# Kernel optimization log

Measured on AMD Instinct MI355X. Metric: run time of the kernel, lower is better.

Reference implementation:

```python
import jax, jax.numpy as jnp
from jax import lax

D_MODEL = 2048
BATCH = 16
SEQ = 256
DEPTH = 4
DEC_BATCH = 2
DEC_SEQ = 1024
PAST_LEN = 256

GRID_W = 64
N_MIXERS = 4
Q_BLOCK = 128
ROPE_BASE = 10000.0
LN_EPS = 1e-5
RMS_EPS = 1e-6
NEG_INF = -1e30
DEEPNORM_ALPHA = (2 * DEPTH) ** 0.25
DEEPNORM_BETA = (8 * DEPTH) ** -0.25

MLA_HEADS = 16
MLA_Q_LORA = 512
MLA_KV_LORA = 512
MLA_NOPE = 128
MLA_ROPE = 64
MLA_V = 128
MLA_SCALE = (MLA_NOPE + MLA_ROPE) ** -0.5

GQA_HEADS = 32
GQA_KV_HEADS = 8
GQA_HEAD_DIM = 64
WINDOW = 128
BAND_BLOCK = 128
GQA_SCALE = GQA_HEAD_DIM ** -0.5

FNET_GROUPS = 4
FNET_GROUP_DIM = D_MODEL // FNET_GROUPS

CONV_WIDTH = 3

PEER_HEADS = 8
PEER_N_KEYS = 128
PEER_N_EXPERTS = PEER_N_KEYS * PEER_N_KEYS
PEER_QUERY_DIM = 256
PEER_HALF = PEER_QUERY_DIM // 2
PEER_TOPK = 16
TOKEN_BLOCK = 128


def layer_norm(x, g, b):
    xf = x.astype(jnp.float32)
    mu = xf.mean(-1, keepdims=True)
    var = jnp.square(xf - mu).mean(-1, keepdims=True)
    return ((xf - mu) * lax.rsqrt(var + LN_EPS) * g.astype(jnp.float32) + b.astype(jnp.float32)).astype(x.dtype)


def rms_norm(x, g):
    xf = x.astype(jnp.float32)
    return (xf * lax.rsqrt(jnp.square(xf).mean(-1, keepdims=True) + RMS_EPS) * g.astype(jnp.float32)).astype(x.dtype)


def ada_modulation(cond, w, b):
    return jnp.split(jax.nn.silu(cond) @ w + b, 6, axis=-1)


def modulate(x, shift, scale):
    return x * (1 + scale[:, None, :]) + shift[:, None, :]


def post_norm(x, delta, gate, g, b):
    return layer_norm(DEEPNORM_ALPHA * x + gate[:, None, :] * delta, g, b)


def axial_rope(x):
    T, R = x.shape[1], x.shape[-1]
    rows = T // GRID_W
    row_id = jnp.repeat(jnp.arange(rows), GRID_W)
    col_id = jnp.tile(jnp.arange(GRID_W), rows)
    half = R // 2
    quarter = half // 2
    inv_freq = ROPE_BASE ** (-jnp.arange(quarter, dtype=jnp.float32) / quarter)

    def rot(xa, pos):
        ang = pos.astype(jnp.float32)[:, None] * inv_freq[None, :]
        cos = jnp.cos(ang)[None, :, None, :]
        sin = jnp.sin(ang)[None, :, None, :]
        x1, x2 = xa[..., :quarter], xa[..., quarter:]
        return jnp.concatenate([x1 * cos - x2 * sin, x1 * sin + x2 * cos], -1)

    xf = x.astype(jnp.float32)
    return jnp.concatenate([rot(xf[..., :half], row_id), rot(xf[..., half:], col_id)], -1).astype(x.dtype)


def block_attention(q, k, v, scale, sink=None):
    B, T, H, dq = q.shape
    Hk, dv = k.shape[2], v.shape[-1]
    G = H // Hk
    nb = T // Q_BLOCK
    qb = q.reshape(B, nb, Q_BLOCK, Hk, G, dq).transpose(1, 0, 2, 3, 4, 5)

    def one_block(qi):
        s = jnp.einsum('bqkgd,bskd->bkgqs', qi, k, preferred_element_type=jnp.float32) * scale
        if sink is not None:
            s_sink = jnp.broadcast_to(sink.reshape(Hk, G)[None, :, :, None, None].astype(jnp.float32), s.shape[:-1] + (1,))
            p = jax.nn.softmax(jnp.concatenate([s, s_sink], -1), axis=-1)[..., :-1]
        else:
            p = jax.nn.softmax(s, axis=-1)
        return jnp.einsum('bkgqs,bskd->bqkgd', p.astype(v.dtype), v)

    o = lax.map(one_block, qb)
    return o.transpose(1, 0, 2, 3, 4, 5).reshape(B, T, H, dv)


def banded_window_attention(q, k, v, k_ctx, v_ctx, sink, scale):
    B, T, H, d = q.shape
    Hk = k.shape[2]
    G = H // Hk
    bb = BAND_BLOCK
    nb = T // bb
    qb = q.reshape(B, nb, bb, Hk, G, d).transpose(1, 0, 2, 3, 4, 5)
    pad = ((0, 0), (bb, bb), (0, 0), (0, 0))
    kp = jnp.pad(k, pad).reshape(B, nb + 2, bb, Hk, d)
    vp = jnp.pad(v, pad).reshape(B, nb + 2, bb, Hk, d)
    kband = jnp.concatenate([kp[:, :-2], kp[:, 1:-1], kp[:, 2:]], axis=2).transpose(1, 0, 2, 3, 4)
    vband = jnp.concatenate([vp[:, :-2], vp[:, 1:-1], vp[:, 2:]], axis=2).transpose(1, 0, 2, 3, 4)
    blk = jnp.arange(nb)
    q_pos = blk[:, None] * bb + jnp.arange(bb)[None, :]
    k_pos = (blk[:, None] - 1) * bb + jnp.arange(3 * bb)[None, :]
    valid = ((jnp.abs(q_pos[:, :, None] - k_pos[:, None, :]) <= WINDOW)
             & (k_pos[:, None, :] >= 0) & (k_pos[:, None, :] < T))
    sink_l = sink.reshape(Hk, G)[None, :, :, None, None].astype(jnp.float32)
    n_band = 3 * bb

    def one_block(args):
        qi, kb, vb, ok = args
        s_band = jnp.einsum('bqkgd,bskd->bkgqs', qi, kb, preferred_element_type=jnp.float32) * scale
        s_band = jnp.where(ok[None, None, None], s_band, NEG_INF)
        s_ctx = jnp.einsum('bqkgd,bskd->bkgqs', qi, k_ctx, preferred_element_type=jnp.float32) * scale
        s_sink = jnp.broadcast_to(sink_l, s_band.shape[:-1] + (1,))
        p = jax.nn.softmax(jnp.concatenate([s_band, s_ctx, s_sink], -1), axis=-1).astype(v.dtype)
        return (jnp.einsum('bkgqs,bskd->bqkgd', p[..., :n_band], vb)
                + jnp.einsum('bkgqs,bskd->bqkgd', p[..., n_band:-1], v_ctx))

    o = lax.map(one_block, (qb, kband, vband, valid))
    return o.transpose(1, 0, 2, 3, 4, 5).reshape(B, T, H, d)


def mla_queries(u, w_dq, q_norm, w_uq):
    B, T, _ = u.shape
    q = (rms_norm(u @ w_dq, q_norm) @ w_uq).reshape(B, T, MLA_HEADS, MLA_NOPE + MLA_ROPE)
    return q[..., :MLA_NOPE], q[..., MLA_NOPE:]


def mla_compress(u, w_dkv, kv_norm):
    kv = u @ w_dkv
    return rms_norm(kv[..., :MLA_KV_LORA], kv_norm), kv[..., MLA_KV_LORA:]


def mla_attend(q_nope, q_rope, ckv, krope, w_uk, w_uv, w_o):
    B, S, _ = ckv.shape
    T = q_nope.shape[1]
    k_nope = (ckv @ w_uk).reshape(B, S, MLA_HEADS, MLA_NOPE)
    v = (ckv @ w_uv).reshape(B, S, MLA_HEADS, MLA_V)
    k = jnp.concatenate([k_nope, jnp.broadcast_to(krope[:, :, None, :], (B, S, MLA_HEADS, MLA_ROPE))], -1)
    q = jnp.concatenate([q_nope, q_rope], -1)
    o = block_attention(q, k, v, MLA_SCALE)
    return o.reshape(B, T, MLA_HEADS * MLA_V) @ w_o


def gqa_split(u, w_qkv):
    B, T, _ = u.shape
    qkv = u @ w_qkv
    nq = GQA_HEADS * GQA_HEAD_DIM
    nk = GQA_KV_HEADS * GQA_HEAD_DIM
    q = qkv[..., :nq].reshape(B, T, GQA_HEADS, GQA_HEAD_DIM)
    k = qkv[..., nq:nq + nk].reshape(B, T, GQA_KV_HEADS, GQA_HEAD_DIM)
    v = qkv[..., nq + nk:].reshape(B, T, GQA_KV_HEADS, GQA_HEAD_DIM)
    return q, k, v


def fourier_mix(u, w_out):
    B, T, D = u.shape
    ug = u.astype(jnp.float32).reshape(B, T, FNET_GROUPS, FNET_GROUP_DIM)
    f = jnp.fft.fftn(ug, axes=(1, 3), norm='ortho').real
    return f.reshape(B, T, D).astype(u.dtype) @ w_out


def short_conv_mix(u, w_in, conv_w, conv_b, w_out):
    D = u.shape[-1]
    b_gate, c_gate, h = jnp.split(u @ w_in, 3, axis=-1)
    z = c_gate * h
    conv = lax.conv_general_dilated(z, conv_w.reshape(CONV_WIDTH, 1, D).astype(z.dtype), window_strides=(1,),
                                    padding=((CONV_WIDTH // 2, CONV_WIDTH // 2),),
                                    dimension_numbers=('NWC', 'WIO', 'NWC'), feature_group_count=D)
    return (b_gate * (conv + conv_b)) @ w_out


def peer_ffn(u, w_q, sub_keys, exp_u, exp_v):
    B, T, D = u.shape
    N = B * T
    xt = u.reshape(N, D)
    q = (xt @ w_q).reshape(N, PEER_HEADS, 2, PEER_HALF)
    s = jnp.einsum('nhcd,hckd->nhck', q, sub_keys, preferred_element_type=jnp.float32)
    v1, i1 = lax.top_k(s[:, :, 0], PEER_TOPK)
    v2, i2 = lax.top_k(s[:, :, 1], PEER_TOPK)
    cand_s = (v1[..., :, None] + v2[..., None, :]).reshape(N, PEER_HEADS, PEER_TOPK * PEER_TOPK)
    cand_i = (i1[..., :, None] * PEER_N_KEYS + i2[..., None, :]).reshape(N, PEER_HEADS, PEER_TOPK * PEER_TOPK)
    top_s, pos = lax.top_k(cand_s, PEER_TOPK)
    idx = jnp.take_along_axis(cand_i, pos, axis=-1)
    gate = jax.nn.softmax(top_s, axis=-1)
    nb = N // TOKEN_BLOCK
    xb = xt.reshape(nb, TOKEN_BLOCK, D)
    ib = idx.reshape(nb, TOKEN_BLOCK, PEER_HEADS * PEER_TOPK)
    gb = gate.reshape(nb, TOKEN_BLOCK, PEER_HEADS * PEER_TOPK)

    def one_block(args):
        xi, ii, gi = args
        h = jnp.einsum('td,ted->te', xi, exp_u[ii], preferred_element_type=jnp.float32)
        a = (jax.nn.gelu(h, approximate=False) * gi).astype(xi.dtype)
        return jnp.einsum('te,ted->td', a, exp_v[ii])

    return lax.map(one_block, (xb, ib, gb)).reshape(B, T, D)


def setup_inputs(seed: int = 0) -> dict:
    key = jax.random.key(seed)
    ks = iter(jax.random.split(key, 40))
    f32 = jnp.float32
    D = D_MODEL

    def nrm(shape, scale):
        return jax.random.normal(next(ks), shape, f32) * scale

    inp = {}
    inp['x_prompt'] = nrm((BATCH, SEQ, D), 1.0)
    inp['x_sample'] = nrm((DEC_BATCH, DEC_SEQ, D), 1.0)
    inp['cache_l0_ckv'] = nrm((DEC_BATCH, PAST_LEN, MLA_KV_LORA), 1.0)
    inp['cache_l0_krope'] = nrm((DEC_BATCH, PAST_LEN, MLA_ROPE), 1.0)
    inp['cache_l1_k'] = nrm((DEC_BATCH, PAST_LEN, GQA_KV_HEADS, GQA_HEAD_DIM), 1.0)
    inp['cache_l1_v'] = nrm((DEC_BATCH, PAST_LEN, GQA_KV_HEADS, GQA_HEAD_DIM), 1.0)
    inp['c'] = nrm((DEC_BATCH, D), 1.0)
    inp['c_ctx'] = nrm((D,), 1.0)
    inp['ada_w'] = nrm((DEPTH, D, 6 * D), 0.5 * D ** -0.5)
    inp['ada_b'] = nrm((DEPTH, 6 * D), 0.01)
    inp['ln1_g'] = 1.0 + nrm((DEPTH, D), 0.01)
    inp['ln1_b'] = nrm((DEPTH, D), 0.01)
    inp['ln2_g'] = 1.0 + nrm((DEPTH, D), 0.01)
    inp['ln2_b'] = nrm((DEPTH, D), 0.01)
    inp['mla_w_dq'] = nrm((D, MLA_Q_LORA), D ** -0.5)
    inp['mla_q_norm'] = 1.0 + nrm((MLA_Q_LORA,), 0.01)
    inp['mla_w_uq'] = nrm((MLA_Q_LORA, MLA_HEADS * (MLA_NOPE + MLA_ROPE)), MLA_Q_LORA ** -0.5)
    inp['mla_w_dkv'] = nrm((D, MLA_KV_LORA + MLA_ROPE), D ** -0.5)
    inp['mla_kv_norm'] = 1.0 + nrm((MLA_KV_LORA,), 0.01)
# ... rest of the reference not shown
```

## Files before the change

kernel.hip:

```cpp
#include <hip/hip_runtime.h>
#include <cstdio>
#include <cstdint>

#ifndef MK_PER_PHASE
#define MK_PER_PHASE 0
#endif

#define LAS __attribute__((address_space(3)))
typedef unsigned short bf16;
typedef short bf16x8 __attribute__((ext_vector_type(8)));
typedef float f32x4 __attribute__((ext_vector_type(4)));
typedef unsigned u32x4 __attribute__((ext_vector_type(4)));
typedef unsigned u32x2 __attribute__((ext_vector_type(2)));
typedef __bf16 bf16x2_t __attribute__((ext_vector_type(2)));
typedef float f32x2 __attribute__((ext_vector_type(2)));
#define GAS __attribute__((address_space(1)))
__device__ __forceinline__ unsigned pack_fp8x4(f32x4 a) { int w = __builtin_amdgcn_cvt_pk_fp8_f32(a[0], a[1], 0, false); w = __builtin_amdgcn_cvt_pk_fp8_f32(a[2], a[3], w, true); return (unsigned)w; }

constexpr int D = 2048, NPR = 4096, MT = 6144, KVR = 6656;
constexpr int NTHR = 512, NWAVE = 8;
constexpr float ALPHA = 1.6817928305074290f;
constexpr float MLA_SCALE = 0.07216878364870322f;
constexpr float GQA_SCALE = 0.125f;
constexpr float LN_EPS = 1e-5f, RMS_EPS = 1e-6f;
// ... 239 lines not shown
        for (int t = 0; t < nt; t += 2) {
            const bool last = (t == nt - 2);
            const char* a1 = cA + (size_t)(t + 1) * kstep;
            const char* a2 = last ? nA : cA + (size_t)(t + 2) * kstep; const char* b2 = last ? nB : cB + (size_t)(t + 2) * kstep;
            const char* a3 = a2 + kstep; const char* b3 = b2 + kstep;
            PG8_LDB(B0, 0, 0); PG8_SCHED; PG8_LDA(At, 0, 0); PG8_STAGE(PG8_SA(1, 1), a1 + hstepA, voffA);
            PG8_WAIT_L(8); PG8_BAR; PG8_WAIT_L(0); PG8_MMA(0, 0, At, B0); PG8_BAR; PG8_SCHED;
            PG8_LDB(B1, 0, 1); PG8_STAGE(PG8_SB(0, 0), b2, voffB);
            PG8_BAR; PG8_WAIT_L(0); PG8_MMA(0, 1, At, B1); PG8_BAR;
            PG8_LDA(At, 0, 1); PG8_STAGE(PG8_SA(0, 0), a2, voffA);
            PG8_BAR; PG8_WAIT_L(0); PG8_MMA(1, 0, At, B0); PG8_BAR; PG8_SCHED;
            PG8_STAGE(PG8_SB(0, 1), b2 + hstepB, voffB);
            PG8_WAIT_V(6); PG8_BAR; PG8_MMA(1, 1, At, B1); PG8_BAR;
            PG8_LDB(B0, 1, 0); PG8_SCHED; PG8_LDA(At, 1, 0); PG8_STAGE(PG8_SA(0, 1), a2 + hstepA, voffA);
            PG8_WAIT_L(8); PG8_BAR; PG8_WAIT_L(0); PG8_MMA(0, 0, At, B0); PG8_BAR; PG8_SCHED;
            PG8_LDB(B1, 1, 1); PG8_STAGE(PG8_SB(1, 0), b3, voffB);
            PG8_BAR; PG8_WAIT_L(0); PG8_MMA(0, 1, At, B1); PG8_BAR;
            PG8_LDA(At, 1, 1); PG8_STAGE(PG8_SA(1, 0), a3, voffA);
            PG8_BAR; PG8_WAIT_L(0); PG8_MMA(1, 0, At, B0); PG8_BAR; PG8_SCHED;
            PG8_STAGE(PG8_SB(1, 1), b3 + hstepB, voffB);
            PG8_WAIT_V(6); PG8_BAR; PG8_MMA(1, 1, At, B1); PG8_BAR;
        }
#pragma unroll
        for (int ai = 0; ai < 2; ++ai)
#pragma unroll
            for (int mm = 0; mm < 4; ++mm) { const int row = cur.pm * BM + ai * HALF + wr * 64 + mm * 16 + fr;
#pragma unroll
                for (int bj = 0; bj < 2; ++bj) E(cur.b1, cur.b2, cur.b3, row, cur.pn * BM + bj * HALF + wc * 32 + 4 * fq, acc[ai][bj][mm][0], acc[ai][bj][mm][1]); }
        if (!has_next) break;
#pragma unroll
        for (int a = 0; a < 2; ++a)
#pragma unroll
            for (int b = 0; b < 2; ++b)
#pragma unroll
                for (int m = 0; m < 4; ++m)
#pragma unroll
                    for (int n = 0; n < 2; ++n) acc[a][b][m][n] = (f32x4){0.f, 0.f, 0.f, 0.f};
        cur = nxt; cA = nA; cB = nB; ++ui;
    }
    PG8_WAIT_V(0);
    if (wr == 0) PG8_BAR;
    PG8_BAR;
#undef PG8_SA
#undef PG8_SB
#undef PG8_STAGE
#undef PG8_LDA
#undef PG8_LDB
#undef PG8_MMA
#undef PG8_WAIT_V
#undef PG8_WAIT_L
#undef PG8_BAR
#undef PG8_SCHED
}
}

struct EpiF32 { float* C; long ldc, s1, s2, s3; float scale;
    __device__ __forceinline__ void operator()(int b1, int b2, int b3, int m, int n, f32x4 v0, f32x4 v1) const {
        float* p = C + b1 * s1 + b2 * s2 + b3 * s3 + (long)m * ldc + n; *(f32x4*)p = v0 * scale; *(f32x4*)(p + 16) = v1 * scale; } };
struct EpiF32N { float* C; long ldc; int nvalid;
    __device__ __forceinline__ void operator()(int, int, int, int m, int n, f32x4 v0, f32x4 v1) const {
        if (n < nvalid) { float* p = C + (long)m * ldc + n; *(f32x4*)p = v0; *(f32x4*)(p + 16) = v1; } } };
struct EpiBf16 { bf16* C; long ldc, s1, s2, s3; float scale;
    __device__ __forceinline__ void operator()(int b1, int b2, int b3, int m, int n, f32x4 v0, f32x4 v1) const {
        bf16* p = C + b1 * s1 + b2 * s2 + b3 * s3 + (long)m * ldc + n; v0 = v0 * scale; v1 = v1 * scale;
        *(u32x2*)p = (u32x2){pk2(v0[0], v0[1]), pk2(v0[2], v0[3])}; *(u32x2*)(p + 16) = (u32x2){pk2(v1[0], v1[1]), pk2(v1[2], v1[3])}; } };
__device__ __forceinline__ void rope4(f32x4& v0, f32x4& v1, int pos, int j0, const float* tab) {
    const f32x4 cs = *(const f32x4*)(tab + pos * 16 + j0), sn = *(const f32x4*)(tab + 1024 + pos * 16 + j0);
    const f32x4 x1 = v0, x2 = v1; v0 = x1 * cs - x2 * sn; v1 = x1 * sn + x2 * cs;
}
struct EpiQMla { bf16* Q; const float* rtab;
    __device__ __forceinline__ void operator()(int, int, int, int m, int n, f32x4 v0, f32x4 v1) const {
        const int d = n % 192, d0 = d & ~31;
        if (m >= NPR && d0 >= 128) { const int t = (m - NPR) & 1023; const int pos = (d0 == 128) ? (t >> 6) : (t & 63); rope4(v0, v1, pos, d & 15, rtab); }
        bf16* p = Q + (long)m * 3072 + n;
        *(u32x2*)p = (u32x2){pk2(v0[0], v0[1]), pk2(v0[2], v0[3])}; *(u32x2*)(p + 16) = (u32x2){pk2(v1[0], v1[1]), pk2(v1[2], v1[3])}; } };
struct EpiKn { bf16* KC;
    __device__ __forceinline__ void operator()(int, int, int, int m, int n, f32x4 v0, f32x4 v1) const {
        bf16* p = KC + ((long)m * 16 + (n >> 7)) * 192 + (n & 127);
        *(u32x2*)p = (u32x2){pk2(v0[0], v0[1]), pk2(v0[2], v0[3])}; *(u32x2*)(p + 16) = (u32x2){pk2(v1[0], v1[1]), pk2(v1[2], v1[3])}; } };
struct EpiResid { float* Y; const float* X; const float* gate;
    __device__ __forceinline__ void operator()(int, int, int, int m, int n, f32x4 v0, f32x4 v1) const {
        const float* gp = gate + cond_of(m) * 12288 + n; const float* xp = X + (long)m * D + n; float* yp = Y + (long)m * D + n;
        const f32x4 g0 = *(const f32x4*)gp, g1 = *(const f32x4*)(gp + 16), x0 = *(const f32x4*)xp, x1 = *(const f32x4*)(xp + 16);
        *(f32x4*)yp = x0 * ALPHA + g0 * v0; *(f32x4*)(yp + 16) = x1 * ALPHA + g1 * v1; } };
struct EpiQkv1 { bf16* Q1; bf16* K1; bf16* VT1; float* outk; float* outv; const float* rtab;
    __device__ __forceinline__ void operator()(int, int, int, int m, int n, f32x4 v0, f32x4 v1) const {
        const int kvr = kvrow_of(m);
        if (n < 2560) {
            if (n >= 2048 && m < NPR) { float* p = outk + (long)m * 512 + (n - 2048); *(f32x4*)p = v0; *(f32x4*)(p + 16) = v1; }
            if (m >= NPR) { const int t = (m - NPR) & 1023; const int pos = ((n & 32) == 0) ? (t >> 6) : (t & 63); rope4(v0, v1, pos, n & 15, rtab); }
            bf16* p = (n < 2048) ? (Q1 + (long)m * 2048 + n) : (K1 + (long)kvr * 512 + (n - 2048));
            *(u32x2*)p = (u32x2){pk2(v0[0], v0[1]), pk2(v0[2], v0[3])}; *(u32x2*)(p + 16) = (u32x2){pk2(v1[0], v1[1]), pk2(v1[2], v1[3])};
        } else {
            const int c = n - 2560;
            if (m < NPR) { float* p = outv + (long)m * 512 + c; *(f32x4*)p = v0; *(f32x4*)(p + 16) = v1; }
#pragma unroll
            for (int i = 0; i < 4; ++i) { VT1[(long)(c + i) * KVR + kvr] = (bf16)f2bf(v0[i]); VT1[(long)(c + 16 + i) * KVR + kvr] = (bf16)f2bf(v1[i]); }
        } } };
struct EpiDft1 { bf16* YTp; bf16* YTs;
    __device__ __forceinline__ void operator()(int g, int, int, int j, int tok, f32x4 v0, f32x4 v1) const {
        const int h = j >> 9, c = j & 511;
#pragma unroll
        for (int q = 0; q < 2; ++q) { const int tk = tok + 16 * q; const f32x4 v = q ? v1 : v0; bf16* p;
            if (tk < NPR) { const int b = tk >> 8, t = tk & 255; p = YTp + ((long)(b * 2048 + g * 512 + c) * 512 + h * 256 + t); }
            else { const int s = tk - NPR, b = s >> 10, t = s & 1023; p = YTs + ((long)(b * 2048 + g * 512 + c) * 2048 + h * 1024 + t); }
            *(u32x2*)p = (u32x2){pk2(v[0], v[1]), pk2(v[2], v[3])}; } } };
// ... 86 lines not shown
        const int P = 2 + L * 16;
#define modL (MODS + L * 3 * 12288)
        if constexpr (L == 0) {
#define T0 ((float*)SCR)
#define QN ((bf16*)(ws + WS_QN))
#define CKV ((bf16*)(ws + WS_CKV))
#define Qb ((bf16*)(ws + WS_Q))
#define KC ((bf16*)(ws + WS_KC))
#define VT ((bf16*)(ws + WS_VT))
#define SCp ((float*)SCR)
#define SCs ((float*)(SCR + 64 * MiB))
            if (IN(P + 0)) { PH_BEGIN;
                ub = 0; GemmP g{Ub, (const bf16*)(ws + WS_W0T), D, D, 0, 0, 0, 0, 0, 0, MT, 1280, D, 1, 1, 1};
                pg8::gemm_phase(F.lds, g, EpiF32N{T0, 1088, 1088}, F.bid, F.nblk, ub);
                ENDPH(P + 0);
            }
            if (IN(P + 1)) { PH_BEGIN;
                const float* qg = IP(I_QNORM); const float* kg = IP(I_KVNORM);
                for (int m = F.gw; m < MT; m += F.ngw) {
                    const float* tr = T0 + (size_t)m * 1088; const int kvr = kvrow_of(m); const int c = F.lane * 8;
                    { f32x4 a = *(const f32x4*)(tr + c), b = *(const f32x4*)(tr + c + 4);
                      float ss = (a[0] * a[0] + a[1] * a[1]) + (a[2] * a[2] + a[3] * a[3]) + (b[0] * b[0] + b[1] * b[1]) + (b[2] * b[2] + b[3] * b[3]);
                      const float r = rsqrtf(wave_sum(ss) * (1.f / 512.f) + RMS_EPS);
                      a = a * r * *(const f32x4*)(qg + c); b = b * r * *(const f32x4*)(qg + c + 4);
                      *(u32x4*)(QN + (size_t)m * 512 + c) = (u32x4){pk2(a[0], a[1]), pk2(a[2], a[3]), pk2(b[0], b[1]), pk2(b[2], b[3])}; }
                    { f32x4 a = *(const f32x4*)(tr + 512 + c), b = *(const f32x4*)(tr + 512 + c + 4);
                      float ss = (a[0] * a[0] + a[1] * a[1]) + (a[2] * a[2] + a[3] * a[3]) + (b[0] * b[0] + b[1] * b[1]) + (b[2] * b[2] + b[3] * b[3]);
                      const float r = rsqrtf(wave_sum(ss) * (1.f / 512.f) + RMS_EPS);
                      a = a * r * *(const f32x4*)(kg + c); b = b * r * *(const f32x4*)(kg + c + 4);
                      *(u32x4*)(CKV + (size_t)kvr * 512 + c) = (u32x4){pk2(a[0], a[1]), pk2(a[2], a[3]), pk2(b[0], b[1]), pk2(b[2], b[3])};
                      if (m < NPR) { float* o = args.out + OUT_CKV + (size_t)m * 512 + c; *(f32x4*)o = a; *(f32x4*)(o + 4) = b; } }
                    { float x = tr[1024 + F.lane];
                      if (m < NPR) args.out[OUT_KR + (size_t)m * 64 + F.lane] = x;
                      else { const int t = (m - NPR) & 1023, e = F.lane, j = e & 15; const int pos = (e < 32) ? (t >> 6) : (t & 63);
                          const float cs = ROPET[pos * 16 + j], sn = ROPET[1024 + pos * 16 + j];
                          const float pr = __shfl_xor(x, 16); x = ((e & 16) == 0) ? (x * cs - pr * sn) : (pr * sn + x * cs); }
                      const bf16 xb = (bf16)f2bf(x);
#pragma unroll
                      for (int h = 0; h < 16; ++h) KC[((size_t)kvr * 16 + h) * 192 + 128 + F.lane] = xb; }
                }
                ENDPH(P + 1);
            }
            if (IN(P + 2)) { PH_BEGIN;
                ub = 0; GemmP g{QN, (const bf16*)(ws + WS_WUQT), 512, 512, 0, 0, 0, 0, 0, 0, MT, 3072, 512, 1, 1, 1};
                pg8::gemm_phase(F.lds, g, EpiQMla{Qb, ROPET}, F.bid, F.nblk, ub);
                GemmP g2{CKV, (const bf16*)(ws + WS_WUKT), 512, 512, 0, 0, 0, 0, 0, 0, KVR, 2048, 512, 1, 1, 1};
                pg8::gemm_phase(F.lds, g2, EpiKn{KC}, F.bid, F.nblk, ub);
                GemmP g3{(const bf16*)(ws + WS_WUVT), CKV, 512, 512, 0, 0, 0, 0, 0, 0, 2048, KVR, 512, 1, 1, 1};
                pg8::gemm_phase(F.lds, g3, EpiBf16{VT, KVR, 0, 0, 0, 1.f}, F.bid, F.nblk, ub);
                ENDPH(P + 2);
            }
            if (IN(P + 3)) { PH_BEGIN;
                ub = 0;
                GemmP gp{Qb, KC, 3072, 3072, 256L * 3072, 192, 0, 256L * 3072, 192, 0, 256, 256, 192, 16, 16, 1};
                sg_gemm(F.lds, gp, EpiF32{SCp, 256, 16L * 256 * 256, 256L * 256, 0, MLA_SCALE}, F.bid, F.nblk, ub);
                GemmP gs{Qb + (size_t)NPR * 3072, KC + (size_t)NPR * 3072, 3072, 3072, 1024L * 3072, 192, 0, 1280L * 3072, 192, 0, 1024, 1280, 192, 2, 16, 1};
                sg_gemm(F.lds, gs, EpiF32{SCs, 1280, 16L * 1024 * 1280, 1024L * 1280, 0, MLA_SCALE}, F.bid, F.nblk, ub);
                ENDPH(P + 3);
            }
            if (IN(P + 4)) { PH_BEGIN;
                for (int r = F.gw; r < 16 * 16 * 256; r += F.ngw) softmax_row<1, false>(SCp + (size_t)r * 256, 0, false, 0.f, F.lane);
                for (int r = F.gw; r < 2 * 16 * 1024; r += F.ngw) softmax_row<5, false>(SCs + (size_t)r * 1280, 0, false, 0.f, F.lane);
                ENDPH(P + 4);
            }
            if (IN(P + 5)) { PH_BEGIN;
                ub = 0;
                GemmP gp{(const bf16*)SCp, VT, 512, KVR, 16L * 256 * 512, 256L * 512, 0, 256, 128L * KVR, 0, 256, 128, 256, 16, 16, 1};
                sg_gemm(F.lds, gp, EpiBf16{Ob, D, 256L * D, 128, 0, 1.f}, F.bid, F.nblk, ub);
                GemmP gs{(const bf16*)SCs, VT + NPR, 2560, KVR, 16L * 1024 * 2560, 1024L * 2560, 0, 1280, 128L * KVR, 0, 1024, 128, 1280, 2, 16, 1};
                sg_gemm(F.lds, gs, EpiBf16{Ob + (size_t)NPR * D, D, 1024L * D, 128, 0, 1.f}, F.bid, F.nblk, ub);
                ENDPH(P + 5);
            }
        } else if constexpr (L == 1) {
#undef SCs
#define SCs ((float*)(SCR + 128 * MiB))
#define Q1 ((bf16*)(ws + WS_Q))
#define K1 ((bf16*)(ws + WS_KC))
#define VT1 ((bf16*)(ws + WS_VT))
            if (IN(P + 0)) { PH_BEGIN;
                const int gt = F.bid * NTHR + F.tid, ngt = F.nblk * NTHR;
                { const float* c1 = IP(I_C1K);
                  for (int i = gt; i < 2 * 256 * 512; i += ngt) { const int b = i >> 17, r = i & 131071; K1[(size_t)(NPR + b * 1280 + 1024) * 512 + r] = (bf16)f2bf(c1[i]); } }
                { const float* c1 = IP(I_C1V);
                  for (int i = gt; i < 2 * 256 * 512; i += ngt) { const int b = i >> 17, s = (i >> 9) & 255, c = i & 511; VT1[(size_t)c * KVR + NPR + b * 1280 + 1024 + s] = (bf16)f2bf(c1[i]); } }
                ub = 0; GemmP g{Ub, (const bf16*)(ws + WS_WQKVT), D, D, 0, 0, 0, 0, 0, 0, MT, 3072, D, 1, 1, 1};
                pg8::gemm_phase(F.lds, g, EpiQkv1{Q1, K1, VT1, args.out + OUT_K1, args.out + OUT_V1, ROPET}, F.bid, F.nblk, ub);
                ENDPH(P + 0);
            }
            if (IN(P + 3)) { PH_BEGIN;
                ub = 0;
                GemmP gp{Q1, K1, D, 512, 256L * D, 256, 64, 256L * 512, 64, 0, 256, 256, 64, 16, 8, 4};
                sg_gemm(F.lds, gp, EpiF32{SCp, 256, 32L * 256 * 256, 4L * 256 * 256, 256L * 256, GQA_SCALE}, F.bid, F.nblk, ub);
                GemmP gs{Q1 + (size_t)NPR * D, K1 + (size_t)NPR * 512, D, 512, 1024L * D, 256, 64, 1280L * 512, 64, 0, 1024, 1280, 64, 2, 8, 4};
                sg_gemm(F.lds, gs, EpiF32{SCs, 1280, 32L * 1024 * 1280, 4L * 1024 * 1280, 1024L * 1280, GQA_SCALE}, F.bid, F.nblk, ub);
                ENDPH(P + 3);
            }
            if (IN(P + 4)) { PH_BEGIN;
                const float* sink = IP(I_SINK);
                for (int r = F.gw; r < 16 * 32 * 256; r += F.ngw) softmax_row<1, false>(SCp + (size_t)r * 256, 0, true, sink[(r >> 8) & 31], F.lane);
                for (int r = F.gw; r < 2 * 32 * 1024; r += F.ngw) softmax_row<5, true>(SCs + (size_t)r * 1280, r & 1023, true, sink[(r >> 10) & 31], F.lane);
                ENDPH(P + 4);
            }
            if (IN(P + 5)) { PH_BEGIN;
                ub = 0;
                GemmP gp{(const bf16*)SCp, VT1, 512, KVR, 32L * 256 * 512, 4L * 256 * 512, 256L * 512, 256, 64L * KVR, 0, 256, 64, 256, 16, 8, 4};
                sg_gemm(F.lds, gp, EpiBf16{Ob, D, 256L * D, 256, 64, 1.f}, F.bid, F.nblk, ub);
                GemmP gs{(const bf16*)SCs, VT1 + NPR, 2560, KVR, 32L * 1024 * 2560, 4L * 1024 * 2560, 1024L * 2560, 1280, 64L * KVR, 0, 1024, 64, 1280, 2, 8, 4};
                sg_gemm(F.lds, gs, EpiBf16{Ob + (size_t)NPR * D, D, 1024L * D, 256, 64, 1.f}, F.bid, F.nblk, ub);
                ENDPH(P + 5);
            }
        } else if constexpr (L == 2) {
#define YTp ((bf16*)SCR)
#define YTs ((bf16*)(SCR + 32 * MiB))
            if (IN(P + 0)) { PH_BEGIN;
                ub = 0; GemmP g{(const bf16*)(ws + WS_CS512), Ub, 512, D, 0, 0, 0, 512, 0, 0, 1024, MT, 512, 4, 1, 1};
                pg8::gemm_phase(F.lds, g, EpiDft1{YTp, YTs}, F.bid, F.nblk, ub);
                ENDPH(P + 0);
            }
            if (IN(P + 5)) { PH_BEGIN;
                ub = 0;
                GemmP gp{(const bf16*)(ws + WS_CT256), YTp, 512, 512, 0, 0, 0, 2048L * 512, 0, 0, 256, 2048, 512, 16, 1, 1};
                pg8::gemm_phase(F.lds, gp, EpiBf16{Ob, D, 256L * D, 0, 0, 0.0027621358640099515f}, F.bid, F.nblk, ub);
                GemmP gs{(const bf16*)(ws + WS_CT1024), YTs, 2048, 2048, 0, 0, 0, 2048L * 2048, 0, 0, 1024, 2048, 2048, 2, 1, 1};
                pg8::gemm_phase(F.lds, gs, EpiBf16{Ob + (size_t)NPR * D, D, 1024L * D, 0, 0, 0.0013810679320049757f}, F.bid, F.nblk, ub);
                ENDPH(P + 5);
            }
        } else {
#define BCH ((bf16*)SCR)
            if (IN(P + 0)) { PH_BEGIN;
                ub = 0; GemmP g{Ub, (const bf16*)(ws + WS_WINT), D, D, 0, 0, 0, 0, 0, 0, MT, 6144, D, 1, 1, 1};
                pg8::gemm_phase(F.lds, g, EpiBf16{BCH, 6144, 0, 0, 0, 1.f}, F.bid, F.nblk, ub);
                ENDPH(P + 0);
            }
            if (IN(P + 5)) { PH_BEGIN;
                const float* cw = IP(I_CONVW); const float* cb = IP(I_CONVB);
                for (int m = F.gw; m < MT; m += F.ngw) {
                    const int t = (m < NPR) ? (m & 255) : ((m - NPR) & 1023); const int T = (m < NPR) ? 256 : 1024;
                    const bool hasp = t > 0, hasn = t < T - 1;
#pragma unroll
                    for (int i = 0; i < 4; ++i) { const int c = i * 512 + F.lane * 8; const bf16* r0 = BCH + (size_t)m * 6144 + c;
                        const u32x4 bb = *(const u32x4*)r0, cc = *(const u32x4*)(r0 + 2048), hh = *(const u32x4*)(r0 + 4096);
                        u32x4 cp = {0u, 0u, 0u, 0u}, hp = cp, cn = cp, hn = cp;
                        if (hasp) { cp = *(const u32x4*)(r0 - 6144 + 2048); hp = *(const u32x4*)(r0 - 6144 + 4096); }
                        if (hasn) { cn = *(const u32x4*)(r0 + 6144 + 2048); hn = *(const u32x4*)(r0 + 6144 + 4096); }
                        unsigned o[4];
#pragma unroll
                        for (int q = 0; q < 4; ++q) { const int d = c + 2 * q;
                            const float z0l = bflo(cp[q]) * bflo(hp[q]), z0h = bfhi(cp[q]) * bfhi(hp[q]);
                            const float z1l = bflo(cc[q]) * bflo(hh[q]), z1h = bfhi(cc[q]) * bfhi(hh[q]);
                            const float z2l = bflo(cn[q]) * bflo(hn[q]), z2h = bfhi(cn[q]) * bfhi(hn[q]);
                            const float yl = bflo(bb[q]) * (cw[d] * z0l + cw[D + d] * z1l + cw[2 * D + d] * z2l + cb[d]);
                            const float yh = bfhi(bb[q]) * (cw[d + 1] * z0h + cw[D + d + 1] * z1h + cw[2 * D + d + 1] * z2h + cb[d + 1]);
                            o[q] = pk2(yl, yh); }
                        *(u32x4*)(Ob + (size_t)m * D + c) = (u32x4){o[0], o[1], o[2], o[3]}; }
                }
                ENDPH(P + 5);
            }
        }
        if (IN(P + 6)) { PH_BEGIN;
            const size_t wofs = (L == 0) ? WS_WOT0 : (L == 1) ? WS_WOT1 : (L == 2) ? WS_WFT : WS_WCOT;
            ub = 0; GemmP g{Ob, (const bf16*)(ws + wofs), D, D, 0, 0, 0, 0, 0, 0, MT, D, D, 1, 1, 1};
            pg8::gemm_phase(F.lds, g, EpiResid{Y, X, modL + 2 * D}, F.bid, F.nblk, ub);
// ... 254 lines not shown
            for (int it = F.gw; it < args.tj_total; it += F.ngw) {
                int j = 0;
#pragma unroll
                for (int q = 1; q < NTJOB; ++q) j = (it >= args.tj[q].first) ? q : j;
                const TJob& J = args.tj[j];
                transpose_item(J.W, J.K, J.N, (bf16*)(ws + J.dst), J.row_off, scr, it - J.first, F.lane);
            }
        }
        const int gt = F.bid * NTHR + F.tid, ngt = F.nblk * NTHR;
        { const float* wq = IP(I_WPQ); bf16* WQb = (bf16*)SCR;
          for (int i = gt; i < 4 * 2048 * 2048 / 8; i += ngt) { const f32x4 a = *(const GAS f32x4*)((const GAS float*)wq + (size_t)i * 8), b = *(const GAS f32x4*)((const GAS float*)wq + (size_t)i * 8 + 4);
              *(GAS u32x4*)((GAS bf16*)WQb + (size_t)i * 8) = (u32x4){pk2(a[0], a[1]), pk2(a[2], a[3]), pk2(b[0], b[1]), pk2(b[2], b[3])}; } }
        if (gt < 1024) { const int pos = gt >> 4, j = gt & 15; const float inv = exp2f(-(float)j * (13.287712379549449f / 16.0f)); float sn, cs; sincosf((float)pos * inv, &sn, &cs);
            ROPET[gt] = cs; ROPET[1024 + gt] = sn; }
        { const float* sk = IP(I_SUBK); bf16* SK = (bf16*)(ws + WS_SK);
          for (int i = gt; i < 4 * 16 * 128 * 128 / 4; i += ngt) { const f32x4 v = *(const f32x4*)(sk + (size_t)i * 4); *(u32x2*)(SK + (size_t)i * 4) = (u32x2){pk2(v[0], v[1]), pk2(v[2], v[3])}; } }
        { bf16* CS = (bf16*)(ws + WS_CS512);
          for (int i = gt; i < 1024 * 512; i += ngt) { const int j = i >> 9, c = i & 511, r = ((j & 511) * c) & 511; const float x = (float)r * (1.f / 256.f); CS[i] = (bf16)f2bf(j < 512 ? cospif(x) : sinpif(x)); } }
        { bf16* CT = (bf16*)(ws + WS_CT256);
          for (int i = gt; i < 256 * 512; i += ngt) { const int t = i >> 9, k = i & 511, r = (t * (k & 255)) & 255; const float x = (float)r * (1.f / 128.f); CT[i] = (bf16)f2bf(k < 256 ? cospif(x) : -sinpif(x)); } }
        { bf16* CT = (bf16*)(ws + WS_CT1024);
          for (int i = gt; i < 1024 * 2048; i += ngt) { const int t = i >> 11, k = i & 2047, r = (t * (k & 1023)) & 1023; const float x = (float)r * (1.f / 512.f); CT[i] = (bf16)f2bf(k < 1024 ? cospif(x) : -sinpif(x)); } }
        { const float* c0 = IP(I_C0CKV); bf16* ckvp = (bf16*)(ws + WS_CKV);
          for (int i = gt; i < 2 * 256 * 512; i += ngt) { const int b = i >> 17, r = i & 131071; ckvp[(size_t)(NPR + b * 1280 + 1024) * 512 + r] = (bf16)f2bf(c0[i]); } }
        { const float* c0 = IP(I_C0KR); bf16* kcp = (bf16*)(ws + WS_KC);
          for (int i = gt; i < 2 * 256 * 64 * 16; i += ngt) { const int h = i & 15, e = i >> 4, j = e & 63, s = (e >> 6) & 255, b = e >> 14;
              kcp[((size_t)(NPR + b * 1280 + 1024 + s) * 16 + h) * 192 + 128 + j] = (bf16)f2bf(c0[e]); } }
        ENDPH(0);
    }
    if (IN(1)) { PH_BEGIN;
        for (int m = F.gw; m < MT; m += F.ngw) {
            const float* xr = (m < NPR) ? IP(I_XP) + (size_t)m * D : IP(I_XS) + (size_t)(m - NPR) * D;
            const float* md = MODS + cond_of(m) * 12288;
#pragma unroll
            for (int i = 0; i < 8; ++i) { const int c = i * 256 + F.lane * 4; const f32x4 v = *(const f32x4*)(xr + c);
                *(f32x4*)(X + (size_t)m * D + c) = v;
                const f32x4 u = v * (*(const f32x4*)(md + D + c) + 1.0f) + *(const f32x4*)(md + c);
                *(u32x2*)(Ub + (size_t)m * D + c) = (u32x2){pk2(u[0], u[1]), pk2(u[2], u[3])}; }
        }
        {
            int ub = 0; GemmP g{(const bf16*)(ws + WS_SK), (const bf16*)SCR, 128, D, 16L * 16384, 16384, 0, (long)D * D, 128, 0, 128, D, 128, 4, 16, 1};
            sg_gemm(F.lds, g, EpiBf16{(bf16*)(ws + WS_WPQT), D, (long)D * D, 128L * D, 0, 1.f}, F.bid, F.nblk, ub);
        }
        ENDPH(1);
    }

    layer_phases<0>(args, F, ws_, lo, hi, bar);
    layer_phases<1>(args, F, ws_, lo, hi, bar);
    layer_phases<2>(args, F, ws_, lo, hi, bar);
    layer_phases<3>(args, F, ws_, lo, hi, bar);
}

static const int kPhases[] = {0, 1,
    2, 3, 4, 5, 6, 7, 8, 9, 10, 11, 12,
    18, 21, 22, 23, 24, 25, 26, 27, 28,
    34, 39, 40, 41, 42, 43, 44,
    50, 55, 56, 57, 58, 59, 60};

extern "C" void kernel_launch(void* const* d_in, const int* in_sizes, int n_in, void* d_out, int out_size, void* d_ws, size_t ws_size, hipStream_t stream) {
    static int grid = 0;
    if (grid == 0) {
        if (n_in != 34 || ws_size < WS_END) { fprintf(stderr, "kernel_launch: unexpected n_in %d / ws_size %zu\n", n_in, ws_size); grid = -1; return; }
        int dev = 0, cus = 0;
        if (hipGetDevice(&dev) != hipSuccess || hipDeviceGetAttribute(&cus, hipDeviceAttributeMultiprocessorCount, dev) != hipSuccess) { grid = -1; return; }
        if (hipFuncSetAttribute((const void*)fwd, hipFuncAttributeMaxDynamicSharedMemorySize, LDS_BYTES) != hipSuccess) { fprintf(stderr, "kernel_launch: hipFuncSetAttribute failed\n"); grid = -1; return; }
        int per_cu = 0;
        if (hipOccupancyMaxActiveBlocksPerMultiprocessor(&per_cu, (const void*)fwd, NTHR, LDS_BYTES) != hipSuccess || per_cu < 1) fprintf(stderr, "kernel_launch: occupancy query says %d\n", per_cu);
        (void)hipGetLastError();
        grid = cus;
    }
    if (grid < 0) return;
    (void)hipMemsetAsync((char*)d_ws + WS_CTL, 0, CTL_BYTES, stream);
    Args a{};
    for (int i = 0; i < 34; ++i) a.in[i] = (const float*)d_in[i];
    a.out = (float*)d_out; a.ws = (unsigned char*)d_ws;
    {
        struct J { int idx; size_t sub; size_t dst; int K, N, row_off; };
        const J js[NTJOB] = {
            {I_WDQ, 0, WS_W0T, 2048, 512, 0}, {I_WDKV, 0, WS_W0T, 2048, 576, 512}, {I_WUQ, 0, WS_WUQT, 512, 3072, 0}, {I_WUK, 0, WS_WUKT, 512, 2048, 0},
            {I_WUV, 0, WS_WUVT, 512, 2048, 0}, {I_WO0, 0, WS_WOT0, 2048, 2048, 0}, {I_WQKV, 0, WS_WQKVT, 2048, 3072, 0}, {I_WO1, 0, WS_WOT1, 2048, 2048, 0},
            {I_WF, 0, WS_WFT, 2048, 2048, 0}, {I_WIN, 0, WS_WINT, 2048, 6144, 0}, {I_WCO, 0, WS_WCOT, 2048, 2048, 0}};
        int first = 0;
        for (int j = 0; j < NTJOB; ++j) { a.tj[j].W = (const float*)d_in[js[j].idx] + js[j].sub; a.tj[j].dst = js[j].dst; a.tj[j].K = js[j].K; a.tj[j].N = js[j].N; a.tj[j].row_off = js[j].row_off; a.tj[j].first = first;
            first += (js[j].K / 64) * (js[j].N / 32); }
        a.tj_total = first;
    }
#if MK_PER_PHASE
    for (size_t i = 0; i < sizeof(kPhases) / sizeof(kPhases[0]); ++i) {
        a.ph_lo = kPhases[i]; a.ph_hi = kPhases[i] + 1;
        hipLaunchKernelGGL(fwd, dim3(grid), dim3(NTHR), LDS_BYTES, stream, a);
    }
#else
    a.ph_lo = 0; a.ph_hi = 1 << 20;
    hipLaunchKernelGGL(fwd, dim3(grid), dim3(NTHR), LDS_BYTES, stream, a);
#endif
    const hipError_t le = hipPeekAtLastError();
    if (le != hipSuccess) fprintf(stderr, "kernel_launch: launch failed: %s\n", hipGetErrorName(le));
}
```

Measured before the change: 3.470 ms.

## Replace materialised score/softmax/PV attention phases with fused flash attention

Replaces the three-phase attention in layers 0 (MLA) and 1 (windowed GQA with sinks): score GEMM into fp32 scratch, row softmax, then PV GEMM. A single fused flash-attention kernel with online softmax now keeps scores in registers, double-buffers K/V tiles through LDS, and for the banded case skips key tiles outside the window. This removes the large fp32 score round-trips through memory and two grid-wide barriers per layer. The cost is a new hand-written MFMA path whose masking, sink handling and exp2 scaling must match the reference, and whose work split is one 128-query tile per block.

```diff
diff --git a/kernel.hip b/kernel.hip
--- a/kernel.hip
+++ b/kernel.hip
@@ -315,6 +315,99 @@
 #undef PG8_BAR
 #undef PG8_SCHED
 }
+}
+
+struct AttnP {
+    const bf16* Q; long ldq; long qb;
+    const bf16* K; long ldk; long kb; int kshift;
+    const bf16* VT; long ldv;
+    bf16* O;
+    const float* sink; float scale;
+    int nb, nh, T, S, Tlat;
+};
+template <int DQ, int DV, bool BAND, bool SINK>
+__device__ __forceinline__ void flash_attn(LAS unsigned char* lds, const AttnP p, int bid, int nblk, int& ubase) {
+    constexpr int KROW = (DQ + 8) * 2, KBYTES = 64 * KROW, VROW = 144, VBYTES = DV * VROW, BUF = KBYTES + VBYTES;
+    constexpr int KCH = 64 * DQ / 8 / 512, VCH = DV * 8 / 512, NKS = DQ / 32, NDF = DV / 16;
+    const int tid = threadIdx.x, lane = tid & 63, wave = __builtin_amdgcn_readfirstlane(tid >> 6), fr = lane & 15, fq = lane >> 4;
+    const int nqt = p.T >> 7, U = p.nb * p.nh * nqt;
+    const int first = (bid - (ubase % nblk) + nblk) % nblk; ubase += U;
+    for (int u = first; u < U; u += nblk) {
+        const int qt = u % nqt, bh = u / nqt, h = bh % p.nh, b = bh / p.nh, hk = h >> p.kshift;
+        const int t0 = qt << 7, tq = t0 + wave * 16 + fr;
+        int lo = 0, hi = (p.S >> 6) - 1, nlat_end = (p.S >> 6);
+        if (BAND) { const int a = t0 - 128; lo = (a > 0 ? a : 0) >> 6; const int e = t0 + 255; hi = ((e < p.Tlat - 1 ? e : p.Tlat - 1) >> 6); nlat_end = p.Tlat >> 6; }
+        const int nlat = hi - lo + 1, ntile = BAND ? nlat + ((p.S - p.Tlat) >> 6) : (p.S >> 6);
+        auto tile_of = [&](int i) -> int { return BAND ? (i < nlat ? lo + i : nlat_end + (i - nlat)) : i; };
+        const bf16* Kb = p.K + ((long)b * p.kb) * p.ldk + hk * DQ;
+        const bf16* Vb = p.VT + ((long)hk * DV) * p.ldv + (long)b * p.kb;
+        bf16x8 qf[NKS];
+        { const bf16* qp = p.Q + (long)b * p.qb + (long)tq * p.ldq + h * DQ + fq * 8;
+#pragma unroll
+          for (int ks = 0; ks < NKS; ++ks) qf[ks] = *(const bf16x8*)(qp + ks * 32); }
+        float mrow = SINK ? p.sink[h] * 1.4426950408889634f : -1.0e30f, lrow = 0.f;
+        f32x4 oacc[NDF];
+#pragma unroll
+        for (int d = 0; d < NDF; ++d) oacc[d] = (f32x4){0.f, 0.f, 0.f, 0.f};
+        u32x4 rk[KCH], rv[VCH];
+        auto gload = [&](int kt) {
+#pragma unroll
+            for (int i = 0; i < KCH; ++i) { const int c = tid + i * 512, r = c / (DQ / 8), kc = c % (DQ / 8); rk[i] = *(const u32x4*)(Kb + (long)(kt * 64 + r) * p.ldk + kc * 8); }
+#pragma unroll
+            for (int i = 0; i < VCH; ++i) { const int c = tid + i * 512, r = c >> 3, kc = c & 7; rv[i] = *(const u32x4*)(Vb + (long)r * p.ldv + kt * 64 + kc * 8); } };
+        auto lstore = [&](int buf) {
+#pragma unroll
+            for (int i = 0; i < KCH; ++i) { const int c = tid + i * 512, r = c / (DQ / 8), kc = c % (DQ / 8); *(LAS u32x4*)(lds + buf * BUF + r * KROW + kc * 16) = rk[i]; }
+#pragma unroll
+            for (int i = 0; i < VCH; ++i) { const int c = tid + i * 512, r = c >> 3, kc = c & 7; *(LAS u32x4*)(lds + buf * BUF + KBYTES + r * VROW + kc * 16) = rv[i]; } };
+        gload(tile_of(0)); lstore(0);
+        __syncthreads();
+        for (int it = 0; it < ntile; ++it) {
+            const int cur = it & 1; const bool more = it + 1 < ntile; const int kt = tile_of(it);
+            if (more) gload(tile_of(it + 1));
+            const LAS unsigned char* kl = lds + cur * BUF; const LAS unsigned char* vl = kl + KBYTES;
+            f32x4 sacc[4];
+#pragma unroll
+            for (int nf = 0; nf < 4; ++nf) { sacc[nf] = (f32x4){0.f, 0.f, 0.f, 0.f};
+#pragma unroll
+                for (int ks = 0; ks < NKS; ++ks) { const bf16x8 kf = *(const LAS bf16x8*)(kl + (16 * nf + fr) * KROW + (ks * 32 + fq * 8) * 2);
+                    sacc[nf] = __builtin_amdgcn_mfma_f32_16x16x32_bf16(kf, qf[ks], sacc[nf], 0, 0, 0); } }
+            float mx = -1.0e30f;
+#pragma unroll
+            for (int nf = 0; nf < 4; ++nf)
+#pragma unroll
+                for (int j = 0; j < 4; ++j) { float v = sacc[nf][j] * p.scale;
+                    if (BAND) { const int sk = kt * 64 + 16 * nf + 4 * fq + j; const int dl = tq - sk; if (sk < p.Tlat && (dl > 128 || dl < -128)) v = -1.0e30f; }
+                    sacc[nf][j] = v; mx = fmaxf(mx, v); }
+            mx = fmaxf(mx, __shfl_xor(mx, 16)); mx = fmaxf(mx, __shfl_xor(mx, 32));
+            const float mnew = fmaxf(mrow, mx), alpha = exp2f(mrow - mnew); mrow = mnew;
+            float ps = 0.f;
+#pragma unroll
+            for (int nf = 0; nf < 4; ++nf)
+#pragma unroll
+                for (int j = 0; j < 4; ++j) { const float e = exp2f(sacc[nf][j] - mnew); sacc[nf][j] = e; ps += e; }
+            lrow = lrow * alpha + ps;
+#pragma unroll
+            for (int d = 0; d < NDF; ++d) oacc[d] = oacc[d] * alpha;
+#pragma unroll
+            for (int ss = 0; ss < 2; ++ss) {
+                const u32x4 pw = {pk2(sacc[2 * ss][0], sacc[2 * ss][1]), pk2(sacc[2 * ss][2], sacc[2 * ss][3]), pk2(sacc[2 * ss + 1][0], sacc[2 * ss + 1][1]), pk2(sacc[2 * ss + 1][2], sacc[2 * ss + 1][3])};
+                const bf16x8 pf = __builtin_bit_cast(bf16x8, pw);
+#pragma unroll
+                for (int d = 0; d < NDF; ++d) { const LAS unsigned char* vp = vl + (16 * d + fr) * VROW + (32 * ss + 4 * fq) * 2;
+                    const u32x2 v0 = *(const LAS u32x2*)vp, v1 = *(const LAS u32x2*)(vp + 32);
+                    const u32x4 vw = {v0[0], v0[1], v1[0], v1[1]};
+                    oacc[d] = __builtin_amdgcn_mfma_f32_16x16x32_bf16(__builtin_bit_cast(bf16x8, vw), pf, oacc[d], 0, 0, 0); } }
+            if (more) lstore(cur ^ 1);
+            __syncthreads();
+        }
+        float lt = lrow; lt += __shfl_xor(lt, 16); lt += __shfl_xor(lt, 32);
+        if (SINK) lt += exp2f(p.sink[h] * 1.4426950408889634f - mrow);
+        const float inv = 1.f / lt;
+        bf16* op = p.O + ((long)b * p.T + tq) * 2048 + h * DV + 4 * fq;
+#pragma unroll
+        for (int d = 0; d < NDF; ++d) { const f32x4 o = oacc[d] * inv; *(u32x2*)(op + 16 * d) = (u32x2){pk2(o[0], o[1]), pk2(o[2], o[3])}; }
+    }
 }
 
 struct EpiF32 { float* C; long ldc, s1, s2, s3; float scale;
@@ -507,24 +600,11 @@
             }
             if (IN(P + 3)) { PH_BEGIN;
                 ub = 0;
-                GemmP gp{Qb, KC, 3072, 3072, 256L * 3072, 192, 0, 256L * 3072, 192, 0, 256, 256, 192, 16, 16, 1};
-                sg_gemm(F.lds, gp, EpiF32{SCp, 256, 16L * 256 * 256, 256L * 256, 0, MLA_SCALE}, F.bid, F.nblk, ub);
-                GemmP gs{Qb + (size_t)NPR * 3072, KC + (size_t)NPR * 3072, 3072, 3072, 1024L * 3072, 192, 0, 1280L * 3072, 192, 0, 1024, 1280, 192, 2, 16, 1};
-                sg_gemm(F.lds, gs, EpiF32{SCs, 1280, 16L * 1024 * 1280, 1024L * 1280, 0, MLA_SCALE}, F.bid, F.nblk, ub);
+                AttnP as{Qb + (size_t)NPR * 3072, 3072, 1024L * 3072, KC + (size_t)NPR * 3072, 3072, 1280, 0, VT + NPR, KVR, Ob + (size_t)NPR * D, nullptr, MLA_SCALE * 1.4426950408889634f, 2, 16, 1024, 1280, 1280};
+                flash_attn<192, 128, false, false>(F.lds, as, F.bid, F.nblk, ub);
+                AttnP ap{Qb, 3072, 256L * 3072, KC, 3072, 256, 0, VT, KVR, Ob, nullptr, MLA_SCALE * 1.4426950408889634f, 16, 16, 256, 256, 256};
+                flash_attn<192, 128, false, false>(F.lds, ap, F.bid, F.nblk, ub);
                 ENDPH(P + 3);
-            }
-            if (IN(P + 4)) { PH_BEGIN;
-                for (int r = F.gw; r < 16 * 16 * 256; r += F.ngw) softmax_row<1, false>(SCp + (size_t)r * 256, 0, false, 0.f, F.lane);
-                for (int r = F.gw; r < 2 * 16 * 1024; r += F.ngw) softmax_row<5, false>(SCs + (size_t)r * 1280, 0, false, 0.f, F.lane);
-                ENDPH(P + 4);
-            }
-            if (IN(P + 5)) { PH_BEGIN;
-                ub = 0;
-                GemmP gp{(const bf16*)SCp, VT, 512, KVR, 16L * 256 * 512, 256L * 512, 0, 256, 128L * KVR, 0, 256, 128, 256, 16, 16, 1};
-                sg_gemm(F.lds, gp, EpiBf16{Ob, D, 256L * D, 128, 0, 1.f}, F.bid, F.nblk, ub);
-                GemmP gs{(const bf16*)SCs, VT + NPR, 2560, KVR, 16L * 1024 * 2560, 1024L * 2560, 0, 1280, 128L * KVR, 0, 1024, 128, 1280, 2, 16, 1};
-                sg_gemm(F.lds, gs, EpiBf16{Ob + (size_t)NPR * D, D, 1024L * D, 128, 0, 1.f}, F.bid, F.nblk, ub);
-                ENDPH(P + 5);
             }
         } else if constexpr (L == 1) {
 #undef SCs
@@ -543,26 +623,12 @@
                 ENDPH(P + 0);
             }
             if (IN(P + 3)) { PH_BEGIN;
-                ub = 0;
-                GemmP gp{Q1, K1, D, 512, 256L * D, 256, 64, 256L * 512, 64, 0, 256, 256, 64, 16, 8, 4};
-                sg_gemm(F.lds, gp, EpiF32{SCp, 256, 32L * 256 * 256, 4L * 256 * 256, 256L * 256, GQA_SCALE}, F.bid, F.nblk, ub);
-                GemmP gs{Q1 + (size_t)NPR * D, K1 + (size_t)NPR * 512, D, 512, 1024L * D, 256, 64, 1280L * 512, 64, 0, 1024, 1280, 64, 2, 8, 4};
-                sg_gemm(F.lds, gs, EpiF32{SCs, 1280, 32L * 1024 * 1280, 4L * 1024 * 1280, 1024L * 1280, GQA_SCALE}, F.bid, F.nblk, ub);
+                ub = 0; const float* sink = IP(I_SINK);
+                AttnP as{Q1 + (size_t)NPR * D, D, 1024L * D, K1 + (size_t)NPR * 512, 512, 1280, 2, VT1 + NPR, KVR, Ob + (size_t)NPR * D, sink, GQA_SCALE * 1.4426950408889634f, 2, 32, 1024, 1280, 1024};
+                flash_attn<64, 64, true, true>(F.lds, as, F.bid, F.nblk, ub);
+                AttnP ap{Q1, D, 256L * D, K1, 512, 256, 2, VT1, KVR, Ob, sink, GQA_SCALE * 1.4426950408889634f, 16, 32, 256, 256, 256};
+                flash_attn<64, 64, false, true>(F.lds, ap, F.bid, F.nblk, ub);
                 ENDPH(P + 3);
-            }
-            if (IN(P + 4)) { PH_BEGIN;
-                const float* sink = IP(I_SINK);
-                for (int r = F.gw; r < 16 * 32 * 256; r += F.ngw) softmax_row<1, false>(SCp + (size_t)r * 256, 0, true, sink[(r >> 8) & 31], F.lane);
-                for (int r = F.gw; r < 2 * 32 * 1024; r += F.ngw) softmax_row<5, true>(SCs + (size_t)r * 1280, r & 1023, true, sink[(r >> 10) & 31], F.lane);
-                ENDPH(P + 4);
-            }
-            if (IN(P + 5)) { PH_BEGIN;
-                ub = 0;
-                GemmP gp{(const bf16*)SCp, VT1, 512, KVR, 32L * 256 * 512, 4L * 256 * 512, 256L * 512, 256, 64L * KVR, 0, 256, 64, 256, 16, 8, 4};
-                sg_gemm(F.lds, gp, EpiBf16{Ob, D, 256L * D, 256, 64, 1.f}, F.bid, F.nblk, ub);
-                GemmP gs{(const bf16*)SCs, VT1 + NPR, 2560, KVR, 32L * 1024 * 2560, 4L * 1024 * 2560, 1024L * 2560, 1280, 64L * KVR, 0, 1024, 64, 1280, 2, 8, 4};
-                sg_gemm(F.lds, gs, EpiBf16{Ob + (size_t)NPR * D, D, 1024L * D, 256, 64, 1.f}, F.bid, F.nblk, ub);
-                ENDPH(P + 5);
             }
         } else if constexpr (L == 2) {
 #define YTp ((bf16*)SCR)
@@ -923,8 +989,8 @@
 }
 
 static const int kPhases[] = {0, 1,
-    2, 3, 4, 5, 6, 7, 8, 9, 10, 11, 12,
-    18, 21, 22, 23, 24, 25, 26, 27, 28,
+    2, 3, 4, 5, 8, 9, 10, 11, 12,
+    18, 21, 24, 25, 26, 27, 28,
     34, 39, 40, 41, 42, 43, 44,
     50, 55, 56, 57, 58, 59, 60};
 
```

New measurement: 2.954 ms. 14.9% less time.
